# Optimization experiments

Hardware: AMD Instinct MI355X
Metric: run time of the kernel (lower is better)

## Reference

```python
"""Two layers of a hybrid diffusion / flow-matching backbone over latent tokens with a context prefix.

Inputs:
  x      (BATCH, SEQ, D_MODEL)      noisy latent tokens (flattened GRID_W-wide latent grid)
  c      (BATCH, D_MODEL)           per-sample conditioning vector (timestep + pooled condition)
  ctx    (BATCH, CTX_LEN, D_MODEL)  context tokens (un-noised prefix, no grid / no position)
  c_ctx  (D_MODEL,)                 learned constant modulation vector for context tokens
  per-layer parameters stacked on a leading DEPTH axis, plus a final RMSNorm gain.
Output:
  (BATCH, SEQ, D_MODEL) latent stream after the final RMSNorm.

Each layer: adaLN-modulated RMSNorm -> ONE combined input projection partitioned into
  [Fourier group | short-conv u, B, C | neighbourhood-attn q, k, v | 3 branch gate logits]
  -> three parallel token mixers (FNet 2-D DFT, gated short conv, 2-D neighbourhood attention
  that also reads all context keys in the same softmax) -> per-branch projection to D_MODEL
  -> per-channel sigmoid-gated sum -> ONE output projection -> adaLN-gated residual;
  then adaLN-modulated RMSNorm -> squared-ReLU MLP -> adaLN-gated residual.
Context tokens run through the same weights (modulated by c_ctx) and read only context tokens.
"""
import jax, jax.numpy as jnp
from jax import lax

D_MODEL = 1024
BATCH = 4
SEQ = 8192
DEPTH = 2

GRID_W = 64
CTX_LEN = 256
HEAD_DIM = 64
N_NA_HEADS = 8
NA_WIDTH = N_NA_HEADS * HEAD_DIM
N_FOURIER_GROUPS = 4
FOURIER_WIDTH = D_MODEL // 4
FOURIER_GROUP = FOURIER_WIDTH // N_FOURIER_GROUPS
CONV_WIDTH = D_MODEL // 4
CONV_K = 3
WIN_ROWS = 8
WIN_COLS = 16
MLP_HIDDEN = 4 * D_MODEL
N_BRANCHES = 3
N_MOD = 6
SPLIT_SIZES = (FOURIER_WIDTH, CONV_WIDTH, CONV_WIDTH, CONV_WIDTH, NA_WIDTH, NA_WIDTH, NA_WIDTH, D_MODEL, D_MODEL, D_MODEL)
IN_WIDTH = FOURIER_WIDTH + 3 * CONV_WIDTH + 3 * NA_WIDTH + N_BRANCHES * D_MODEL
KV_START = FOURIER_WIDTH + 3 * CONV_WIDTH + NA_WIDTH
KV_END = KV_START + 2 * NA_WIDTH
EPS = 1e-6
NEG = -1e30


def rmsnorm(x, g):
    xf = x.astype(jnp.float32)
    y = xf * lax.rsqrt(jnp.mean(xf * xf, axis=-1, keepdims=True) + EPS)
    return (y * g.astype(jnp.float32)).astype(x.dtype)


def modulate(h, shift, scale):
    return h * (1 + scale) + shift


def split_proj(p):
    parts, off = [], 0
    for s in SPLIT_SIZES:
        parts.append(p[..., off:off + s])
        off += s
    return parts


def to_heads(t):
    return t.reshape(t.shape[0], t.shape[1], N_NA_HEADS, HEAD_DIM)


def fourier_mix(u):
    b, n, _ = u.shape
    uf = u.astype(jnp.float32).reshape(b, n, N_FOURIER_GROUPS, FOURIER_GROUP)
    y = jnp.fft.fftn(uf, axes=(1, 3), norm="ortho").real
    return y.reshape(b, n, FOURIER_WIDTH).astype(u.dtype)


def short_conv(u, gate_b, gate_c, w):
    z = gate_c * u
    y = lax.conv_general_dilated(
        z, w[:, None, :].astype(z.dtype), window_strides=(1,),
        padding=((CONV_K // 2, CONV_K // 2),),
        dimension_numbers=("NWC", "WIO", "NWC"), feature_group_count=CONV_WIDTH)
    return gate_b * y


def neighbourhood_attention(q, k, v, k_ctx, v_ctx, rel_bias):
    b, n, _ = q.shape
    rows = n // GRID_W
    kr = min(WIN_ROWS, rows)
    kc = WIN_COLS
    grid = (b, rows, GRID_W, N_NA_HEADS, HEAD_DIM)
    q, k, v = q.reshape(grid), k.reshape(grid), v.reshape(grid)
    r = jnp.arange(rows)
    row_start = jnp.clip(r - kr // 2, 0, rows - kr)
    row_idx = row_start[:, None] + jnp.arange(kr)[None, :]
    k_rows = k[:, row_idx]
    v_rows = v[:, row_idx]
    cols = jnp.arange(GRID_W)
    col_start = jnp.clip(cols - kc // 2, 0, GRID_W - kc)
    col_in = (cols[None, :] >= col_start[:, None]) & (cols[None, :] < col_start[:, None] + kc)
    dr = row_idx - r[:, None] + (WIN_ROWS - 1)
    dc = jnp.clip(cols[None, :] - cols[:, None], -(WIN_COLS - 1), WIN_COLS - 1) + (WIN_COLS - 1)
    bias = rel_bias[:, dr[:, None, :, None], dc[None, :, None, :]].astype(jnp.float32)
    scale = HEAD_DIM ** -0.5
    s_win = jnp.einsum('brqhd,brikhd->bhrqik', q, k_rows).astype(jnp.float32) * scale + bias
    s_win = jnp.where(col_in[None, None, None, :, None, :], s_win, NEG)
    s_ctx = jnp.einsum('brqhd,bjhd->bhrqj', q, k_ctx).astype(jnp.float32) * scale
    n_win = kr * GRID_W
    logits = jnp.concatenate([s_win.reshape(b, N_NA_HEADS, rows, GRID_W, n_win), s_ctx], axis=-1)
    p = jax.nn.softmax(logits, axis=-1).astype(v.dtype)
    p_win = p[..., :n_win].reshape(s_win.shape)
    p_ctx = p[..., n_win:]
    out = (jnp.einsum('bhrqik,brikhd->brqhd', p_win, v_rows)
           + jnp.einsum('bhrqj,bjhd->brqhd', p_ctx, v_ctx))
    return out.reshape(b, n, NA_WIDTH)


def context_attention(q, k, v):
    b, l = q.shape[0], q.shape[1]
    s = jnp.einsum('blhd,bmhd->bhlm', q, k).astype(jnp.float32) * (HEAD_DIM ** -0.5)
    p = jax.nn.softmax(s, axis=-1).astype(v.dtype)
    return jnp.einsum('bhlm,bmhd->blhd', p, v).reshape(b, l, NA_WIDTH)


def merge_branches(f, cv, at, g_f, g_c, g_a, w_f, w_c, w_a, w_o):
    m = (jax.nn.sigmoid(g_f) * (f @ w_f) + jax.nn.sigmoid(g_c) * (cv @ w_c)
         + jax.nn.sigmoid(g_a) * (at @ w_a))
    return m @ w_o


def sq_relu_mlp(h, w1, w2):
    a = jax.nn.relu(h @ w1)
    return (a * a) @ w2


def setup_inputs(seed: int = 0) -> dict:
    key = jax.random.key(seed)
    ks = jax.random.split(key, 20)
    nrm = lambda k, shape, s: jax.random.normal(k, shape, jnp.float32) * s
    return {
        "x": nrm(ks[0], (BATCH, SEQ, D_MODEL), 1.0),
        "c": nrm(ks[1], (BATCH, D_MODEL), 1.0),
        "ctx": nrm(ks[2], (BATCH, CTX_LEN, D_MODEL), 1.0),
        "c_ctx": nrm(ks[3], (D_MODEL,), 1.0),
        "ada_w": nrm(ks[4], (DEPTH, D_MODEL, N_MOD * D_MODEL), 0.5 * D_MODEL ** -0.5),
        "ada_b": nrm(ks[5], (DEPTH, N_MOD * D_MODEL), 0.02),
        "norm1_g": 1.0 + nrm(ks[6], (DEPTH, D_MODEL), 0.02),
        "norm2_g": 1.0 + nrm(ks[7], (DEPTH, D_MODEL), 0.02),
        "w_in": nrm(ks[8], (DEPTH, D_MODEL, IN_WIDTH), D_MODEL ** -0.5),
        "conv_w": nrm(ks[9], (DEPTH, CONV_K, CONV_WIDTH), CONV_K ** -0.5),
        "rel_bias": nrm(ks[10], (DEPTH, N_NA_HEADS, 2 * WIN_ROWS - 1, 2 * WIN_COLS - 1), 0.1),
        "w_fourier": nrm(ks[11], (DEPTH, FOURIER_WIDTH, D_MODEL), FOURIER_WIDTH ** -0.5),
        "w_conv": nrm(ks[12], (DEPTH, CONV_WIDTH, D_MODEL), CONV_WIDTH ** -0.5),
        "w_attn": nrm(ks[13], (DEPTH, NA_WIDTH, D_MODEL), NA_WIDTH ** -0.5),
        "w_o": nrm(ks[14], (DEPTH, D_MODEL, D_MODEL), D_MODEL ** -0.5),
        "mlp_w1": nrm(ks[15], (DEPTH, D_MODEL, MLP_HIDDEN), D_MODEL ** -0.5),
        "mlp_w2": nrm(ks[16], (DEPTH, MLP_HIDDEN, D_MODEL), MLP_HIDDEN ** -0.5),
        "final_g": 1.0 + nrm(ks[17], (D_MODEL,), 0.02),
    }


def reference(x, c, ctx, c_ctx, ada_w, ada_b, norm1_g, norm2_g, w_in, conv_w, rel_bias,
              w_fourier, w_conv, w_attn, w_o, mlp_w1, mlp_w2, final_g):
    for l in range(DEPTH):
        last = l == DEPTH - 1
        mod = jax.nn.silu(c) @ ada_w[l] + ada_b[l]
        sh1, sc1, g1, sh2, sc2, g2 = [m[:, None, :] for m in jnp.split(mod, N_MOD, axis=-1)]
        mod_c = jax.nn.silu(c_ctx) @ ada_w[l] + ada_b[l]
        csh1, csc1, cg1, csh2, csc2, cg2 = jnp.split(mod_c, N_MOD, axis=-1)

        hc = modulate(rmsnorm(ctx, norm1_g[l]), csh1, csc1)
        if last:
            kv_c = hc @ w_in[l][:, KV_START:KV_END]
            k_c, v_c = to_heads(kv_c[..., :NA_WIDTH]), to_heads(kv_c[..., NA_WIDTH:])
        else:
            pc = split_proj(hc @ w_in[l])
            k_c, v_c = to_heads(pc[5]), to_heads(pc[6])

        hx = modulate(rmsnorm(x, norm1_g[l]), sh1, sc1)
        px = split_proj(hx @ w_in[l])
        f_x = fourier_mix(px[0])
        cv_x = short_conv(px[1], px[2], px[3], conv_w[l])
        at_x = neighbourhood_attention(px[4], px[5], px[6], k_c, v_c, rel_bias[l])
        x = x + g1 * merge_branches(f_x, cv_x, at_x, px[7], px[8], px[9],
                                    w_fourier[l], w_conv[l], w_attn[l], w_o[l])

        if not last:
            f_c = fourier_mix(pc[0])
            cv_c = short_conv(pc[1], pc[2], pc[3], conv_w[l])
            at_c = context_attention(to_heads(pc[4]), k_c, v_c)
            ctx = ctx + cg1 * merge_branches(f_c, cv_c, at_c, pc[7], pc[8], pc[9],
                                             w_fourier[l], w_conv[l], w_attn[l], w_o[l])

        x = x + g2 * sq_relu_mlp(modulate(rmsnorm(x, norm2_g[l]), sh2, sc2), mlp_w1[l], mlp_w2[l])
        if not last:
            ctx = ctx + cg2 * sq_relu_mlp(modulate(rmsnorm(ctx, norm2_g[l]), csh2, csc2),
                                          mlp_w1[l], mlp_w2[l])
    return rmsnorm(x, final_g)
```

## Files before the change

### kernel.hip

```cpp
#include <hip/hip_runtime.h>
#include <cstdio>
#include <cstdint>

#ifndef MK_MULTI
#define MK_MULTI 0
#endif

namespace pg8 {
#define PG8_LAS __attribute__((address_space(3)))
typedef unsigned short bf16_t;
typedef short bf16x8 __attribute__((ext_vector_type(8)));
typedef float f32x4 __attribute__((ext_vector_type(4)));
typedef unsigned u32x4 __attribute__((ext_vector_type(4)));
constexpr int BM = 256, BK = 64, HALF = 128, HTB = HALF * BK * 2, STAGE_BYTES = 8 * HTB, NXCD = 8, WGM = 8;

__host__ __device__ __forceinline__ int lds_byte(int r, int c) { const int st = (r >> 4) * 2 + (c >> 5), rr = r & 15, cc = c & 31, ob = rr * 64 + cc * 2; return st * 1024 + (ob ^ (((ob >> 9) & 1) << 5)); }
__host__ __device__ __forceinline__ void stage_rc(int b, int& R, int& C) { const int st = b / 1024, sb = b % 1024, swz = sb ^ (((sb >> 9) & 1) << 5); R = (st >> 1) * 16 + swz / 64; C = (st & 1) * 32 + (swz % 64) / 2; }
__host__ __device__ __forceinline__ int perm32(int rho) { const int n = rho >> 4, i = rho & 15; return 8 * (i >> 2) + 4 * n + (i & 3); }

struct Unit { int pm, pn, br; };

template <int REP> struct StaticOrder {
    int nM, nN, nwg, G, c;
    __device__ void init(int M, int N, int G_, int c_) { nM = M / BM; nN = N / BM; nwg = nM * nN; G = G_; c = c_; }
    __device__ __forceinline__ bool next(int i, Unit& u) const {
        const int it = i / REP; u.br = i - it * REP;
        const long L = (long)it * G + c; if (L >= nwg) return false;
        int wgid = (int)L; { const int q = nwg / NXCD, r = nwg % NXCD, xcd = wgid % NXCD, off = wgid / NXCD; wgid = (xcd < r ? xcd * (q + 1) : r * (q + 1) + (xcd - r) * q) + off; }
        const int nig = WGM * nN, gid = wgid / nig, fm = gid * WGM, gsz = (nM - fm) < WGM ? (nM - fm) : WGM;
        u.pm = fm + ((wgid % nig) % gsz); u.pn = (wgid % nig) / gsz; return true;
    }
};

template <bool MERGE> struct Prob {
    const bf16_t* A; const bf16_t* Bt; int lda, ldb, K;
    __device__ __forceinline__ int nt(const Unit& u) const { if (MERGE) return u.br == 2 ? 8 : 4; return K / BK; }
    __device__ __forceinline__ int koff(const Unit& u) const { if (MERGE) return u.br * 256; return 0; }
    __device__ __forceinline__ const char* a(const Unit& u) const { return (const char*)(A + (size_t)u.pm * BM * lda + koff(u)); }
    __device__ __forceinline__ const char* b(const Unit& u) const { return (const char*)(Bt + (size_t)u.pn * BM * ldb + koff(u)); }
};

__device__ __forceinline__ unsigned cvt_pk_bf16(float lo, float hi) { unsigned r; asm volatile("v_cvt_pk_bf16_f32 %0, %1, %2" : "=v"(r) : "v"(lo), "v"(hi)); return r; }

template <class Epi, class Sched, class PROB>
__device__ __forceinline__ void gemm_phase(PG8_LAS unsigned char* lds, const PROB P, const Sched& S, const Epi& E) {
    int tid = threadIdx.x; asm volatile("" : "+v"(tid));
    const int wid = __builtin_amdgcn_readfirstlane(tid >> 6), lane = tid & 63, wr = wid >> 2, wc = wid & 3, fr = lane & 15, fq = lane >> 4;
    unsigned voffA[2], voffB[2];
#pragma unroll
    for (int i = 0; i < 2; ++i) { int R, C; stage_rc(tid * 16 + i * 8192, R, C); const int Rb = Epi::PERM ? ((R & ~31) + perm32(R & 31)) : R;
        voffA[i] = (unsigned)(R * P.lda + C) * 2u; voffB[i] = (unsigned)(Rb * P.ldb + C) * 2u; }
    const size_t kstep = (size_t)(BK * 2);
    const size_t hstepA = (size_t)HALF * P.lda * 2, hstepB = (size_t)HALF * P.ldb * 2;
    const unsigned ldsw = (unsigned)wid * 1024u;
    const int aoff = lds_byte(wr * 64 + fr, fq * 8), boff = lds_byte(wc * 32 + fr, fq * 8);
#define PG8_SA(b, h) (((b) * 2 + (h)) * HTB)
// ... 303 lines not shown
    for (int item = C.bx; item < 2 * 8 * 12; item += C.G) {
        const int l = item / 96, rem = item % 96, kc = rem / 12, jb = rem % 12;
        __syncthreads();
        for (int e = C.tid; e < 5 * 128; e += NTHR) { const int g = e >> 7, k = kc * 128 + (e & 127); const float v = g < 4 ? cvec[g * DM + k] : cctx[k]; sl[e] = v / (1.0f + __expf(-v)); }
        __syncthreads();
        const int j = jb * 512 + C.tid; float a0 = 0.f, a1 = 0.f, a2 = 0.f, a3 = 0.f, a4 = 0.f;
        const float* wp = ada_w + ((size_t)l * DM + kc * 128) * NMOD + j;
#pragma unroll 4
        for (int k = 0; k < 128; ++k) { const float w = wp[(size_t)k * NMOD]; a0 += sl[k] * w; a1 += sl[128 + k] * w; a2 += sl[256 + k] * w; a3 += sl[384 + k] * w; a4 += sl[512 + k] * w; }
        float* pp = modp + ((size_t)(l * 8 + kc) * 5) * NMOD + j;
        pp[0] = a0; pp[NMOD] = a1; pp[2 * NMOD] = a2; pp[3 * NMOD] = a3; pp[4 * NMOD] = a4;
    }
    for (int m = C.gt; m < 8192; m += C.NGT) { float s, c; sincospif((float)m * (1.0f / 4096.0f), &s, &c); tw[m] = make_float2(c, s); }
}
__device__ __forceinline__ void ph_mod_reduce(const Ctx& C) {
    const float* ada_b = ARGF(A_ADAB); const float* modp = WSP(float, WS_MODP); float* mod = WSP(float, WS_MOD);
    for (int e = C.gt; e < 2 * 5 * NMOD; e += C.NGT) { const int l = e / (5 * NMOD), r = e % (5 * NMOD), j = r % NMOD; float s = ada_b[l * NMOD + j];
#pragma unroll
        for (int kc = 0; kc < 8; ++kc) s += modp[(size_t)(l * 8 + kc) * 5 * NMOD + r];
        mod[e] = s; }
}
__device__ __forceinline__ void ph_weights(const Ctx& C, int l) {
    LAS float* scr = (LAS float*)(C.lds + C.wave * 16384);
    const int lane = C.lane;
    const float* Win = ARGF(A_WIN) + (size_t)l * DM * NIN_ORIG;
    bf16* win_t = WSP(bf16, WS_WIN); bf16* wm_t = WSP(bf16, WS_WM);
    constexpr int I_IN = (DM / 64) * ((NIN_ORIG - 256) / 32), I_F = (256 / 64) * (DM / 32), I_A = (512 / 64) * (DM / 32), I_O = (DM / 64) * (DM / 32), I_1 = (DM / 64) * (FF / 32), I_2 = (FF / 64) * (DM / 32);
    constexpr int NITEMS = I_IN + 2 * I_F + I_A + I_O + I_1 + I_2;
    for (int it = C.gw; it < NITEMS; it += C.NGW) {
        int r = it;
        if (r < I_IN) { transpose_item(Win + 256, NIN_ORIG, NIN_ORIG - 256, win_t, DM, 512, 0, scr, r, lane); continue; } r -= I_IN;
        if (r < I_F) { transpose_item(ARGF(A_WF) + (size_t)l * 256 * DM, DM, DM, wm_t, DM, 0, 0, scr, r, lane); continue; } r -= I_F;
        if (r < I_F) { transpose_item(ARGF(A_WC) + (size_t)l * 256 * DM, DM, DM, wm_t, DM, 0, 256, scr, r, lane); continue; } r -= I_F;
        if (r < I_A) { transpose_item(ARGF(A_WA) + (size_t)l * 512 * DM, DM, DM, wm_t, DM, 0, 512, scr, r, lane); continue; } r -= I_A;
        if (r < I_O) { transpose_item(ARGF(A_WO) + (size_t)l * DM * DM, DM, DM, WSP(bf16, WS_WO), DM, 0, 0, scr, r, lane); continue; } r -= I_O;
        if (r < I_1) { transpose_item(ARGF(A_W1) + (size_t)l * DM * FF, FF, FF, WSP(bf16, WS_W1), DM, 0, 0, scr, r, lane); continue; } r -= I_1;
        transpose_item(ARGF(A_W2) + (size_t)l * FF * DM, DM, DM, WSP(bf16, WS_W2), FF, 0, 0, scr, r, lane);
    }
    for (int it = C.gw; it < 4 * 32; it += C.NGW) {
        const int g = it >> 5, k0 = (it & 31) * 32, kl = lane & 31, pq = lane >> 5;
        LAS float* tile = scr;
        LAS float* ct = scr + 32 * 65;
        { float s, c; sincospif((float)lane * (1.0f / 32.0f), &s, &c); ct[lane] = c; ct[64 + lane] = s; }
#pragma unroll 8
        for (int kk = 0; kk < 32; ++kk) tile[kk * 65 + lane] = Win[(size_t)(k0 + kk) * NIN_ORIG + g * 64 + lane];
        LDS_WAIT(); asm volatile("" ::: "memory");
        for (int kc = 0; kc < 64; ++kc) { float p = 0.f;
#pragma unroll 8
            for (int c = 0; c < 64; ++c) p += tile[kl * 65 + c] * ct[pq * 64 + ((c * kc) & 63)];
            win_t[(size_t)(pq * 256 + g * 64 + kc) * DM + k0 + kl] = (bf16)f2bf(p); }
        LDS_WAIT(); asm volatile("" ::: "memory");
    }
}
__device__ __forceinline__ void ph_norm(const Ctx& C, const float* xl, const float* xc, const float* gn, const float* shb  , bf16* dst) {
    const int lane = C.lane;
    for (int row = C.gw; row < MT; row += C.NGW) {
        const bool isc = row >= ML; const int grp = isc ? 4 : (row >> 13);
        const float* xr = isc ? xc + (size_t)(row - ML) * DM : xl + (size_t)row * DM;
        f32x4 v[4]; float s2 = 0.f;
#pragma unroll
        for (int j = 0; j < 4; ++j) { v[j] = *(const f32x4*)(xr + 4 * lane + 256 * j); s2 += (v[j].x * v[j].x + v[j].y * v[j].y) + (v[j].z * v[j].z + v[j].w * v[j].w); }
        const float rstd = 1.0f / sqrtf(wave_sum(s2) * (1.0f / DM) + EPS);
        const float* sh = shb + grp * NMOD; const float* sc = sh + DM;
#pragma unroll
        for (int j = 0; j < 4; ++j) { const int c0 = 4 * lane + 256 * j; const f32x4 gg = *(const f32x4*)(gn + c0), s1 = *(const f32x4*)(sc + c0), h1 = *(const f32x4*)(sh + c0);
            const f32x4 y = (v[j] * rstd * gg) * (s1 + 1.0f) + h1;
            v2u o; o.x = pk2(y.x, y.y); o.y = pk2(y.z, y.w); *(v2u*)(dst + (size_t)row * DM + c0) = o; }
    }
}
__device__ __forceinline__ void ph_mixers(const Ctx& C, int l) {
    const float2* tw = WSP(const float2, WS_TW); const bf16* pxa = WSP(const bf16, WS_PXA); bf16* mix = WSP(bf16, WS_HX);
    const int lane = C.lane;
    for (int e = C.gt; e < NB * 256 * 256; e += C.NGT) {
        const int kc = e & 255, k = (e >> 8) & 255, bb = e >> 16;
        const bf16* src = pxa + ((size_t)ML + bb * 256) * NPXA + kc; float y = 0.f;
#pragma unroll 4
        for (int n = 0; n < 256; ++n) { const float2 w = tw[((n * k) & 255) * 32]; y += bf2f(src[(size_t)n * NPXA + OFF_P]) * w.x - bf2f(src[(size_t)n * NPXA + OFF_Q]) * w.y; }
        mix[((size_t)ML + bb * 256 + k) * DM + kc] = (bf16)f2bf(y * (1.0f / 128.0f));
    }
    const float* cw = ARGF(A_CONVW) + l * 3 * 256;
    for (int e = C.gt; e < MT * 32; e += C.NGT) {
        const int row = e >> 5, ch = (e & 31) * 8;
        const int pos = row < ML ? (row & (SEQ - 1)) : ((row - ML) & 255), len = row < ML ? SEQ : 256;
        const bf16* pr = pxa + (size_t)row * NPXA;
        const v4u u1 = *(const v4u*)(pr + OFF_CU + ch), c1 = *(const v4u*)(pr + OFF_CC + ch), b1 = *(const v4u*)(pr + OFF_CB + ch);
        v4u u0 = (v4u){0, 0, 0, 0}, c0 = u0, u2 = u0, c2 = u0;
        if (pos > 0) { u0 = *(const v4u*)(pr - NPXA + OFF_CU + ch); c0 = *(const v4u*)(pr - NPXA + OFF_CC + ch); }
        if (pos < len - 1) { u2 = *(const v4u*)(pr + NPXA + OFF_CU + ch); c2 = *(const v4u*)(pr + NPXA + OFF_CC + ch); }
        float o[8];
#pragma unroll
        for (int j = 0; j < 4; ++j) {
            const unsigned a0 = u0[j], d0 = c0[j], a1 = u1[j], d1 = c1[j], a2 = u2[j], d2 = c2[j], bb = b1[j];
            const int cA = ch + 2 * j, cB = cA + 1;
            o[2 * j] = bflo(bb) * (cw[cA] * bflo(a0) * bflo(d0) + cw[256 + cA] * bflo(a1) * bflo(d1) + cw[512 + cA] * bflo(a2) * bflo(d2));
            o[2 * j + 1] = bfhi(bb) * (cw[cB] * bfhi(a0) * bfhi(d0) + cw[256 + cB] * bfhi(a1) * bfhi(d1) + cw[512 + cB] * bfhi(a2) * bfhi(d2));
        }
        v4u w; w.x = pk2(o[0], o[1]); w.y = pk2(o[2], o[3]); w.z = pk2(o[4], o[5]); w.w = pk2(o[6], o[7]);
        *(v4u*)(mix + (size_t)row * DM + 256 + ch) = w;
    }
}

typedef short bf16x8_t __attribute__((ext_vector_type(8)));
typedef short v4i16_t __attribute__((ext_vector_type(4)));
constexpr int AT_KW = 0, AT_VW = 73728, AT_BT = 147456;
__device__ __forceinline__ void attn_tile(LAS unsigned char* lds, const int (&ka)[2][2], const int (&va)[2][4], int rowoff, const bf16x8_t (&qf)[2],
                                          const LAS float* brow  , const int (&dc)[2][4], unsigned vmask, f32x4 (&o)[4], float& m, float& l) {
    constexpr float SC = 0.18033688011112042f;
    f32x4 s[2];
#pragma unroll
    for (int t = 0; t < 2; ++t) { s[t] = (f32x4){0.f, 0.f, 0.f, 0.f};
#pragma unroll
        for (int ks = 0; ks < 2; ++ks) { const bf16x8_t kf = *(const LAS bf16x8_t*)(lds + ka[t][ks] + rowoff); s[t] = __builtin_amdgcn_mfma_f32_16x16x32_bf16(kf, qf[ks], s[t], 0, 0, 0); } }
    float tmax = -1e30f;
#pragma unroll
    for (int t = 0; t < 2; ++t)
#pragma unroll
        for (int i = 0; i < 4; ++i) { float v = s[t][i] * SC; if (brow) { v += brow[dc[t][i]]; if (!((vmask >> (t * 4 + i)) & 1u)) v = -1e30f; } s[t][i] = v; tmax = fmaxf(tmax, v); }
    tmax = fmaxf(tmax, __shfl_xor(tmax, 16)); tmax = fmaxf(tmax, __shfl_xor(tmax, 32));
    const float mn = fmaxf(m, tmax), alpha = __builtin_amdgcn_exp2f(m - mn); m = mn;
    float ps = 0.f;
#pragma unroll
    for (int t = 0; t < 2; ++t)
#pragma unroll
        for (int i = 0; i < 4; ++i) { const float p = __builtin_amdgcn_exp2f(s[t][i] - mn); s[t][i] = p; ps += p; }
    l = l * alpha + ps;
    v4u pw; pw.x = pg8::cvt_pk_bf16(s[0][0], s[0][1]); pw.y = pg8::cvt_pk_bf16(s[0][2], s[0][3]); pw.z = pg8::cvt_pk_bf16(s[1][0], s[1][1]); pw.w = pg8::cvt_pk_bf16(s[1][2], s[1][3]);
    const bf16x8_t pf = __builtin_bit_cast(bf16x8_t, pw);
#pragma unroll
    for (int db = 0; db < 4; ++db) {
        const v4i16_t lo = __builtin_amdgcn_ds_read_tr16_b64_v4i16((LAS v4i16_t*)(lds + va[0][db] + rowoff));
        const v4i16_t hi = __builtin_amdgcn_ds_read_tr16_b64_v4i16((LAS v4i16_t*)(lds + va[1][db] + rowoff));
        const bf16x8_t vf = (bf16x8_t){lo[0], lo[1], lo[2], lo[3], hi[0], hi[1], hi[2], hi[3]};
        o[db] = o[db] * alpha;
        o[db] = __builtin_amdgcn_mfma_f32_16x16x32_bf16(vf, pf, o[db], 0, 0, 0);
    }
}
__device__ __forceinline__ void attn_addr(int kc0off, int li, int fq, int (&ka)[2][2], int (&va)[2][4]) {
#pragma unroll
    for (int t = 0; t < 2; ++t) {
        const int rk = kc0off + 16 * t + li;
#pragma unroll
        for (int ks = 0; ks < 2; ++ks) ka[t][ks] = AT_KW + rk * 128 + (((4 * ks + fq) ^ ((rk >> 1) & 7)) * 16);
        const int rv = kc0off + 16 * t + 4 * fq + (li >> 2), p = li & 3;
#pragma unroll
        for (int db = 0; db < 4; ++db) va[t][db] = AT_VW + rv * 128 + (((2 * db + (p >> 1)) ^ (((rv >> 1) & 3) << 1)) * 16) + (p & 1) * 8;
    }
}

__device__ __forceinline__ size_t zt_off(int b) { return b < 2 ? WS_TB + (size_t)b * 8 * MiB : (b == 2 ? (size_t)502 * MiB : WS_WIN); }
__device__ __forceinline__ void ph_t1(const Ctx& C) {
    const bf16* pxa = WSP(const bf16, WS_PXA); const int lane = C.lane;
    LAS unsigned short* tile = (LAS unsigned short*)(C.lds + C.wave * 9216);
    for (int it = C.gw; it < 4 * 2 * 128 * 4; it += C.NGW) {
        const int kcb = it & 3, n2 = (it >> 2) & 127, pq = (it >> 9) & 1, b = it >> 10;
#pragma unroll
        for (int i = 0; i < 8; ++i) { const int q = i * 64 + lane, n1 = q >> 3, cc = q & 7;
            const v4u v = *(const v4u*)(pxa + ((size_t)b * SEQ + n1 * 128 + n2) * NPXA + pq * 256 + kcb * 64 + cc * 8);
            *(LAS v4u*)(tile + n1 * 72 + cc * 8) = v; }
        LDS_WAIT(); asm volatile("" ::: "memory");
        bf16* zt = WSP(bf16, zt_off(b)) + ((size_t)(pq * 256 + kcb * 64 + lane) * SEQ + n2 * 64);
#pragma unroll
        for (int c = 0; c < 8; ++c) { v4u o;
            o.x = (unsigned)tile[(8 * c + 0) * 72 + lane] | ((unsigned)tile[(8 * c + 1) * 72 + lane] << 16); o.y = (unsigned)tile[(8 * c + 2) * 72 + lane] | ((unsigned)tile[(8 * c + 3) * 72 + lane] << 16);
            o.z = (unsigned)tile[(8 * c + 4) * 72 + lane] | ((unsigned)tile[(8 * c + 5) * 72 + lane] << 16); o.w = (unsigned)tile[(8 * c + 6) * 72 + lane] | ((unsigned)tile[(8 * c + 7) * 72 + lane] << 16);
            *(v4u*)(zt + 8 * c) = o; }
        LDS_WAIT(); asm volatile("" ::: "memory");
    }
}
typedef float f32x16 __attribute__((ext_vector_type(16)));
constexpr int FT_C64 = 0, FT_S64 = 9216, FT_C128 = 18432, FT_S128 = FT_C128 + 34816, FT_TW = FT_S128 + 34816;
static_assert(FT_TW + 65536 <= LDSCTL_OFF, "fft lds");
__device__ __forceinline__ int crow16(int r, int h) { return (r & 3) + 8 * (r >> 2) + 4 * h; }
__device__ __forceinline__ void ph_fft(const Ctx& C) {
    LAS unsigned char* lds = C.lds; const int tid = C.tid, lane = C.lane, w = C.wave, h = lane >> 5, c = lane & 31;
    const float2* tw = WSP(const float2, WS_TW); bf16* mix = WSP(bf16, WS_HX);
    { LAS float* twl = (LAS float*)(lds + FT_TW);
      for (int m = tid; m < 8192; m += NTHR) { const float2 v = tw[m]; twl[2 * m] = v.x; twl[2 * m + 1] = v.y; }
      LAS unsigned short* c64 = (LAS unsigned short*)(lds + FT_C64); LAS unsigned short* s64 = (LAS unsigned short*)(lds + FT_S64);
      for (int e = tid; e < 4096; e += NTHR) { const int k1 = e >> 6, n1 = e & 63; const float2 v = tw[((n1 * k1) & 63) * 128]; c64[k1 * 72 + n1] = (unsigned short)f2bf(v.x); s64[k1 * 72 + n1] = (unsigned short)f2bf(v.y); }
      LAS unsigned short* c128 = (LAS unsigned short*)(lds + FT_C128); LAS unsigned short* s128 = (LAS unsigned short*)(lds + FT_S128);
      for (int e = tid; e < 16384; e += NTHR) { const int k2 = e >> 7, p = e & 127, q = p & 15, n2 = (p & ~15) + (q & 3) + ((q >> 2) & 1) * 8 + ((q >> 3) & 1) * 4;
          const float2 v = tw[((n2 * k2) & 127) * 64]; c128[k2 * 136 + p] = (unsigned short)f2bf(v.x); s128[k2 * 136 + p] = (unsigned short)f2bf(v.y); }
    }
    __syncthreads();
    const int kb = w >> 2, k1 = 32 * kb + c;
    for (int sq = C.bx * 4 + (w & 3); sq < NB * 256; sq += C.G * 4) {
        const int b = sq >> 8, kc = sq & 255;
        const bf16* zp = WSP(const bf16, zt_off(b)) + (size_t)kc * SEQ; const bf16* zq = zp + (size_t)256 * SEQ;
        f32x16 acc[4];
#pragma unroll
        for (int rb2 = 0; rb2 < 4; ++rb2) acc[rb2] = (f32x16){};
#pragma unroll 1
        for (int rb = 0; rb < 4; ++rb) {
            const int n2 = 32 * rb + c;
            f32x16 xr = {}, xi = {};
#pragma unroll
            for (int ks = 0; ks < 4; ++ks) {
                const bf16x8_t cf = *(const LAS bf16x8_t*)(lds + FT_C64 + (k1 * 72 + 16 * ks + 8 * h) * 2), sf = *(const LAS bf16x8_t*)(lds + FT_S64 + (k1 * 72 + 16 * ks + 8 * h) * 2);
                const bf16x8_t pf = *(const bf16x8_t*)(zp + n2 * 64 + 16 * ks + 8 * h), qf = *(const bf16x8_t*)(zq + n2 * 64 + 16 * ks + 8 * h);
                const v4u t = __builtin_bit_cast(v4u, qf) ^ 0x80008000u; const bf16x8_t qn = __builtin_bit_cast(bf16x8_t, t);
                xr = __builtin_amdgcn_mfma_f32_32x32x16_bf16(pf, cf, xr, 0, 0, 0); xi = __builtin_amdgcn_mfma_f32_32x32x16_bf16(pf, sf, xi, 0, 0, 0);
                xi = __builtin_amdgcn_mfma_f32_32x32x16_bf16(qf, cf, xi, 0, 0, 0); xr = __builtin_amdgcn_mfma_f32_32x32x16_bf16(qn, sf, xr, 0, 0, 0); }
            bf16x8_t bre[2], bim[2];
            const LAS float* twb = (const LAS float*)(lds + FT_TW) + 2 * ((32 * rb + 4 * h) * k1);
#pragma unroll
            for (int sblk = 0; sblk < 2; ++sblk) {
                float tr[8], ti[8];
#pragma unroll
                for (int r8 = 0; r8 < 8; ++r8) { const int r = 8 * sblk + r8; const LAS float* t = twb + 2 * (crow16(r, 0) * k1); const float tc = t[0], ts = t[1];
                    tr[r8] = xr[r] * tc - xi[r] * ts; ti[r8] = -(xr[r] * ts + xi[r] * tc); }
                v4u a, bq;
                a.x = pg8::cvt_pk_bf16(tr[0], tr[1]); a.y = pg8::cvt_pk_bf16(tr[2], tr[3]); a.z = pg8::cvt_pk_bf16(tr[4], tr[5]); a.w = pg8::cvt_pk_bf16(tr[6], tr[7]);
                bq.x = pg8::cvt_pk_bf16(ti[0], ti[1]); bq.y = pg8::cvt_pk_bf16(ti[2], ti[3]); bq.z = pg8::cvt_pk_bf16(ti[4], ti[5]); bq.w = pg8::cvt_pk_bf16(ti[6], ti[7]);
                bre[sblk] = __builtin_bit_cast(bf16x8_t, a); bim[sblk] = __builtin_bit_cast(bf16x8_t, bq); }
#pragma unroll
            for (int rb2 = 0; rb2 < 4; ++rb2) {
                const int k2 = 32 * rb2 + c;
#pragma unroll
                for (int sblk = 0; sblk < 2; ++sblk) {
                    const bf16x8_t ac = *(const LAS bf16x8_t*)(lds + FT_C128 + (k2 * 136 + 32 * rb + 16 * sblk + 8 * h) * 2), as = *(const LAS bf16x8_t*)(lds + FT_S128 + (k2 * 136 + 32 * rb + 16 * sblk + 8 * h) * 2);
                    acc[rb2] = __builtin_amdgcn_mfma_f32_32x32x16_bf16(ac, bre[sblk], acc[rb2], 0, 0, 0); acc[rb2] = __builtin_amdgcn_mfma_f32_32x32x16_bf16(as, bim[sblk], acc[rb2], 0, 0, 0); }
            }
        }
        bf16* op = mix + ((size_t)b * SEQ + k1 + 256 * h) * DM + kc;
#pragma unroll
        for (int rb2 = 0; rb2 < 4; ++rb2)
#pragma unroll
            for (int r = 0; r < 16; ++r) op[(size_t)(64 * (32 * rb2 + crow16(r, 0))) * DM] = (bf16)f2bf(acc[rb2][r] * 0.001381067932f);
    }
}
__device__ __forceinline__ void ph_attn(const Ctx& C, int l) {
    const bf16* pxa = WSP(const bf16, WS_PXA); bf16* mix = WSP(bf16, WS_HX);
    const float* rb = ARGF(A_RELB) + (size_t)l * 8 * 15 * 31;
    LAS unsigned char* lds = C.lds; LAS float* biasT = (LAS float*)(lds + AT_BT);
    const int lane = C.lane, w = C.wave, fq = lane >> 4, li = lane & 15, tid = C.tid;
    const int nunits = 2048 + (l == 0 ? 64 : 0);
    for (int u = C.bx; u < nunits; u += C.G) {
        const bool isc = u >= 2048;
        int b, h, rp; if (!isc) { b = u >> 9; h = (u >> 6) & 7; rp = u & 63; } else { const int v = u - 2048; b = v >> 4; h = (v >> 1) & 7; rp = v & 1; }
        __syncthreads();
        for (int e = tid; e < 465; e += NTHR) biasT[e] = rb[h * 465 + e] * 1.4426950408889634f;
        const int R0 = min(max(2 * rp - 4, 0), 120);
        if (!isc) {
            for (int p = w; p < 72; p += 8) {
                const int tokl = p * 8 + (lane >> 3), lr = tokl >> 6, col = tokl & 63, gr = min(R0 + lr, 127), cp = lane & 7;
                const bf16* src = pxa + ((size_t)b * SEQ + gr * 64 + col) * NPXA + h * 64;
                __builtin_amdgcn_global_load_lds((const unsigned*)(src + OFF_K + ((cp ^ ((tokl >> 1) & 7)) * 8)), (LAS unsigned*)(lds + AT_KW + p * 1024), 16, 0, 0);
                __builtin_amdgcn_global_load_lds((const unsigned*)(src + OFF_V + ((cp ^ (((tokl >> 1) & 3) << 1)) * 8)), (LAS unsigned*)(lds + AT_VW + p * 1024), 16, 0, 0);
            }
        }
        int r = 0, qc = 0; size_t token;
        if (!isc) { r = 2 * rp + (w >> 2); qc = 16 * (w & 3) + li; token = (size_t)b * SEQ + r * 64 + qc; }
        else token = (size_t)ML + b * 256 + rp * 128 + 16 * w + li;
        bf16x8_t qf[2];
#pragma unroll
        for (int ks = 0; ks < 2; ++ks) qf[ks] = *(const bf16x8_t*)(pxa + token * NPXA + OFF_QQ + h * 64 + 32 * ks + 8 * fq);
        f32x4 o[4]; float m = -1e30f, lsum = 0.f;
#pragma unroll
        for (int db = 0; db < 4; ++db) o[db] = (f32x4){0.f, 0.f, 0.f, 0.f};
        int ka[2][2], va[2][4], dc[2][4];
        asm volatile("s_waitcnt vmcnt(0)" ::: "memory");
        __syncthreads();
        if (!isc) {
            const int cb = w & 3, kc0 = cb == 0 ? 0 : cb == 1 ? 8 : cb == 2 ? 24 : 32;
            attn_addr(kc0, li, fq, ka, va);
            const int csq = min(max(qc - 8, 0), 48); unsigned vmask = 0u;
#pragma unroll
            for (int t = 0; t < 2; ++t)
#pragma unroll
                for (int i = 0; i < 4; ++i) { const int kcol = kc0 + 16 * t + 4 * fq + i; if (kcol >= csq && kcol < csq + 16) vmask |= 1u << (t * 4 + i); dc[t][i] = min(max(kcol - qc + 15, 0), 30); }
            const int rsr = min(max(r - 4, 0), 120), lr0 = rsr - R0;
            for (int j = 0; j < 8; ++j) {
                const int dr = rsr + j - r + 7;
                attn_tile(lds, ka, va, (lr0 + j) * 8192, qf, biasT + dr * 31, dc, vmask, o, m, lsum);
            }
        }
        __syncthreads();
        for (int p = w; p < 32; p += 8) {
            const int tokl = p * 8 + (lane >> 3), cp = lane & 7;
            const bf16* src = pxa + ((size_t)ML + b * 256 + tokl) * NPXA + h * 64;
            __builtin_amdgcn_global_load_lds((const unsigned*)(src + OFF_K + ((cp ^ ((tokl >> 1) & 7)) * 8)), (LAS unsigned*)(lds + AT_KW + p * 1024), 16, 0, 0);
            __builtin_amdgcn_global_load_lds((const unsigned*)(src + OFF_V + ((cp ^ (((tokl >> 1) & 3) << 1)) * 8)), (LAS unsigned*)(lds + AT_VW + p * 1024), 16, 0, 0);
        }
        attn_addr(0, li, fq, ka, va);
        asm volatile("s_waitcnt vmcnt(0)" ::: "memory");
        __syncthreads();
        for (int ct = 0; ct < 8; ++ct) attn_tile(lds, ka, va, ct * 4096, qf, (const LAS float*)nullptr, dc, 0xffu, o, m, lsum);
        lsum += __shfl_xor(lsum, 16); lsum += __shfl_xor(lsum, 32);
        const float inv = 1.0f / lsum;
        bf16* op = mix + token * DM + 512 + h * 64 + 4 * fq;
#pragma unroll
        for (int db = 0; db < 4; ++db) { v2u ov; ov.x = pk2(o[db][0] * inv, o[db][1] * inv); ov.y = pk2(o[db][2] * inv, o[db][3] * inv); *(v2u*)(op + 16 * db) = ov; }
    }
}
__device__ __forceinline__ void ph_final(const Ctx& C) {
    float* out = (float*)(GAS float*)ldarg(C, A_OUT); const float* fg = ARGF(A_FG); const int lane = C.lane;
    for (int row = C.gw; row < ML; row += C.NGW) {
        float* xr = out + (size_t)row * DM;
        f32x4 v[4]; float s2 = 0.f;
#pragma unroll
        for (int j = 0; j < 4; ++j) { v[j] = *(const f32x4*)(xr + 4 * lane + 256 * j); s2 += (v[j].x * v[j].x + v[j].y * v[j].y) + (v[j].z * v[j].z + v[j].w * v[j].w); }
        const float rstd = 1.0f / sqrtf(wave_sum(s2) * (1.0f / DM) + EPS);
#pragma unroll
        for (int j = 0; j < 4; ++j) { const int c0 = 4 * lane + 256 * j; const f32x4 gg = *(const f32x4*)(fg + c0); *(f32x4*)(xr + c0) = v[j] * rstd * gg; }
    }
}

struct Args { const void* p[A_NARGS]; int ph_lo, ph_hi; };

__global__ void __launch_bounds__(NTHR, 2) fwd_kernel(Args args) {
    extern __shared__ __attribute__((aligned(16))) unsigned char lds_raw[];
    Ctx C;
    C.lds = (LAS unsigned char*)lds_raw;
    C.tid = threadIdx.x; C.lane = C.tid & 63; C.wave = __builtin_amdgcn_readfirstlane(C.tid >> 6);
    C.G = gridDim.x; C.bx = blockIdx.x;
    C.gw = C.bx * NWAVES + C.wave; C.NGW = C.G * NWAVES; C.gt = C.bx * NTHR + C.tid; C.NGT = C.G * NTHR;
    for (int u = C.tid; u < (LDS_BYTES - LDSCTL_OFF) / 4; u += NTHR) ((LAS unsigned*)(C.lds + LDSCTL_OFF))[u] = 0u;
    __syncthreads();
    if (C.tid < A_NARGS) ((LAS unsigned long long*)(C.lds + LARGS_OFF))[C.tid] = (unsigned long long)args.p[C.tid];
    __syncthreads();
    volatile LAS unsigned* MISC = (volatile LAS unsigned*)(C.lds + MISC_OFF);
    gu32* ctl = (gu32*)WSP(unsigned, WS_CTL);
    XcdBarrier bar; bar.bar = (unsigned*)(ctl + CW_BAR); bar.x = 0; bar.st = nullptr;
    if (!MK_MULTI) bar = xcd_barrier_post((unsigned*)(ctl + CW_BAR), MISC + 8);
    const int lo = args.ph_lo, hi = args.ph_hi;

    const Ctx C0 = C;
    for (int step = lo; step < hi; ++step) {
        Ctx C = C0;
        asm volatile("" : "+v"(C.tid), "+v"(C.lane), "+v"(C.gt), "+s"(C.wave), "+s"(C.bx), "+s"(C.G), "+s"(C.gw), "+s"(C.NGW), "+s"(C.NGT));
        const int ls = step - 2, l = ls >= NS ? 1 : 0, k = (step < 2) ? -1 - step : (step == NSTEPS - 1 ? 100 : ls - l * NS);
        if (k == -1) ph_mod_partial(C);
        else if (k == -2) ph_mod_reduce(C);
        else if (k == 0) {
            ph_weights(C, l);
            const float* modl = WSP(const float, WS_MOD) + (size_t)l * 5 * NMOD;
            ph_norm(C, l == 0 ? ARGF(A_X) : ARGF(A_OUT), l == 0 ? ARGF(A_CTX) : WSP(const float, WS_CTXX), ARGF(A_N1G) + l * DM, modl, WSP(bf16, WS_HX));
        } else if (k == 1) {
            pg8::Prob<false> P{WSP(const bf16, WS_HX), WSP(const bf16, WS_WIN), DM, DM, DM}; pg8::StaticOrder<1> S; S.init(MT, NIN, C.G, C.bx);
            EpiIn E{WSP(bf16, WS_PXA), WSP(bf16, WS_PXG)};
            pg8::gemm_phase(C.lds, P, S, E);
        } else if (k == 2) {
            ph_t1(C); ph_mixers(C, l); ph_attn(C, l);
        } else if (k == 3) {
            ph_fft(C);
        } else if (k == 4) {
            pg8::Prob<true> P{WSP(const bf16, WS_HX), WSP(const bf16, WS_WM), DM, DM, DM}; pg8::StaticOrder<3> S; S.init(MT, DM, C.G, C.bx);
            EpiMerge E{WSP(bf16, WS_M), WSP(const bf16, WS_PXG)};
            pg8::gemm_phase(C.lds, P, S, E);
        } else if (k == 5) {
            pg8::Prob<false> P{WSP(const bf16, WS_M), WSP(const bf16, WS_WO), DM, DM, DM}; pg8::StaticOrder<1> S; S.init(MT, DM, C.G, C.bx);
            EpiRes E{l == 0 ? ARGF(A_X) : ARGF(A_OUT), l == 0 ? ARGF(A_CTX) : WSP(const float, WS_CTXX), (float*)(GAS float*)ldarg(C, A_OUT), WSP(float, WS_CTXX), WSP(const float, WS_MOD) + (size_t)l * 5 * NMOD + 2 * DM};
            pg8::gemm_phase(C.lds, P, S, E);
        } else if (k == 6) {
            const float* modl = WSP(const float, WS_MOD) + (size_t)l * 5 * NMOD;
            ph_norm(C, ARGF(A_OUT), WSP(const float, WS_CTXX), ARGF(A_N2G) + l * DM, modl + 3 * DM, WSP(bf16, WS_HX));
        } else if (k == 7) {
            pg8::Prob<false> P{WSP(const bf16, WS_HX), WSP(const bf16, WS_W1), DM, DM, DM}; pg8::StaticOrder<1> S; S.init(MT, FF, C.G, C.bx);
            EpiAct E{WSP(bf16, WS_ACT)};
            pg8::gemm_phase(C.lds, P, S, E);
        } else if (k == 8) {
            pg8::Prob<false> P{WSP(const bf16, WS_ACT), WSP(const bf16, WS_W2), FF, FF, FF}; pg8::StaticOrder<1> S; S.init(MT, DM, C.G, C.bx);
            EpiRes E{ARGF(A_OUT), WSP(const float, WS_CTXX), (float*)(GAS float*)ldarg(C, A_OUT), WSP(float, WS_CTXX), WSP(const float, WS_MOD) + (size_t)l * 5 * NMOD + 5 * DM};
            pg8::gemm_phase(C.lds, P, S, E);
        } else ph_final(C);
        if (step + 1 < hi) { if (MK_MULTI) { if (C.tid == 0) __hip_atomic_store(ctl + CW_TMO, 0xBADu, RLX_AGENT); } else xcd_barrier(bar); }
    }
}

extern "C" void kernel_launch(void* const* d_in, const int* in_sizes, int n_in, void* d_out, int out_size, void* d_ws, size_t ws_size, hipStream_t stream) {
    static int grid = 0;
    if (grid == 0) {
        if (n_in != 18 || out_size != ML * DM || ws_size < WS_END) { fprintf(stderr, "kernel_launch: unexpected shapes (n_in %d out %d ws %zu)\n", n_in, out_size, ws_size); grid = -1; return; }
        int dev = 0, cus = 0;
        if (hipGetDevice(&dev) != hipSuccess || hipDeviceGetAttribute(&cus, hipDeviceAttributeMultiprocessorCount, dev) != hipSuccess) { grid = -1; return; }
        if (hipFuncSetAttribute((const void*)fwd_kernel, hipFuncAttributeMaxDynamicSharedMemorySize, LDS_BYTES) != hipSuccess) { fprintf(stderr, "kernel_launch: hipFuncSetAttribute failed\n"); grid = -1; return; }
        int per_cu = 0;
        if (hipOccupancyMaxActiveBlocksPerMultiprocessor(&per_cu, (const void*)fwd_kernel, NTHR, LDS_BYTES) != hipSuccess || per_cu < 1) fprintf(stderr, "kernel_launch: occupancy query reports %d\n", per_cu);
        (void)hipGetLastError();
        grid = cus;
    }
    if (grid < 0) return;
    (void)hipMemsetAsync((char*)d_ws + WS_CTL, 0, CTL_ZERO_BYTES, stream);
    Args a{};
    for (int i = 0; i < 18; ++i) a.p[i] = d_in[i];
    a.p[A_OUT] = d_out; a.p[A_WS] = d_ws;
#if MK_MULTI
    for (int s = 0; s < NSTEPS; ++s) { a.ph_lo = s; a.ph_hi = s + 1; hipLaunchKernelGGL(fwd_kernel, dim3(grid), dim3(NTHR), LDS_BYTES, stream, a); }
#else
    a.ph_lo = 0; a.ph_hi = NSTEPS; hipLaunchKernelGGL(fwd_kernel, dim3(grid), dim3(NTHR), LDS_BYTES, stream, a);
#endif
}
```

Before: 4.039 ms.

## Skip last-layer context work, restructure FFT twiddles and stores, add phase probe

In the last layer, the per-layer GEMM, norm and conv phases now cover only latent rows, because context output is never used there. The context Fourier mix runs only in layer 0 and computes two output frequencies per wave to reuse loads, and the conv weights are loaded as vectors. The FFT phase builds its twiddles from two small LDS tables instead of staging the full table, uses an XCD-aware work order, and stages outputs through LDS so global writes are coalesced, at the cost of extra block barriers. A compile-time probe macro for repeating phases is also added and is off by default.

```diff
diff --git a/kernel.hip b/kernel.hip
--- a/kernel.hip
+++ b/kernel.hip
@@ -2,6 +2,11 @@
 #include <cstdio>
 #include <cstdint>
 
+#ifndef PROBE_K
+#define PROBE_K -99
+#define PROBE_N 1
+#define PROBE_SUB 7
+#endif
 #ifndef MK_MULTI
 #define MK_MULTI 0
 #endif
@@ -411,9 +416,9 @@
         LDS_WAIT(); asm volatile("" ::: "memory");
     }
 }
-__device__ __forceinline__ void ph_norm(const Ctx& C, const float* xl, const float* xc, const float* gn, const float* shb  , bf16* dst) {
+__device__ __forceinline__ void ph_norm(const Ctx& C, const float* xl, const float* xc, const float* gn, const float* shb  , bf16* dst, int nrows) {
     const int lane = C.lane;
-    for (int row = C.gw; row < MT; row += C.NGW) {
+    for (int row = C.gw; row < nrows; row += C.NGW) {
         const bool isc = row >= ML; const int grp = isc ? 4 : (row >> 13);
         const float* xr = isc ? xc + (size_t)(row - ML) * DM : xl + (size_t)row * DM;
         f32x4 v[4]; float s2 = 0.f;
@@ -430,15 +435,21 @@
 __device__ __forceinline__ void ph_mixers(const Ctx& C, int l) {
     const float2* tw = WSP(const float2, WS_TW); const bf16* pxa = WSP(const bf16, WS_PXA); bf16* mix = WSP(bf16, WS_HX);
     const int lane = C.lane;
-    for (int e = C.gt; e < NB * 256 * 256; e += C.NGT) {
-        const int kc = e & 255, k = (e >> 8) & 255, bb = e >> 16;
-        const bf16* src = pxa + ((size_t)ML + bb * 256) * NPXA + kc; float y = 0.f;
-#pragma unroll 4
-        for (int n = 0; n < 256; ++n) { const float2 w = tw[((n * k) & 255) * 32]; y += bf2f(src[(size_t)n * NPXA + OFF_P]) * w.x - bf2f(src[(size_t)n * NPXA + OFF_Q]) * w.y; }
-        mix[((size_t)ML + bb * 256 + k) * DM + kc] = (bf16)f2bf(y * (1.0f / 128.0f));
+    if (l == 0) {
+        for (int it = C.gw; it < NB * 4 * 128; it += C.NGW) {
+            const int kp = it & 127, kcb = (it >> 7) & 3, bb = it >> 9, k0 = 2 * kp, kc = kcb * 64 + lane;
+            const bf16* src = pxa + ((size_t)ML + bb * 256) * NPXA + kc; float y0 = 0.f, y1 = 0.f;
+#pragma unroll 8
+            for (int n = 0; n < 256; ++n) { const float p = bf2f(src[(size_t)n * NPXA + OFF_P]), q = bf2f(src[(size_t)n * NPXA + OFF_Q]);
+                const float2 w0 = tw[((n * k0) & 255) * 32], w1 = tw[((n * (k0 + 1)) & 255) * 32];
+                y0 += p * w0.x - q * w0.y; y1 += p * w1.x - q * w1.y; }
+            mix[((size_t)ML + bb * 256 + k0) * DM + kc] = (bf16)f2bf(y0 * (1.0f / 128.0f));
+            mix[((size_t)ML + bb * 256 + k0 + 1) * DM + kc] = (bf16)f2bf(y1 * (1.0f / 128.0f));
+        }
     }
     const float* cw = ARGF(A_CONVW) + l * 3 * 256;
-    for (int e = C.gt; e < MT * 32; e += C.NGT) {
+    const int nrows = l == 0 ? MT : ML;
+    for (int e = C.gt; e < nrows * 32; e += C.NGT) {
         const int row = e >> 5, ch = (e & 31) * 8;
         const int pos = row < ML ? (row & (SEQ - 1)) : ((row - ML) & 255), len = row < ML ? SEQ : 256;
         const bf16* pr = pxa + (size_t)row * NPXA;
@@ -446,13 +457,15 @@
         v4u u0 = (v4u){0, 0, 0, 0}, c0 = u0, u2 = u0, c2 = u0;
         if (pos > 0) { u0 = *(const v4u*)(pr - NPXA + OFF_CU + ch); c0 = *(const v4u*)(pr - NPXA + OFF_CC + ch); }
         if (pos < len - 1) { u2 = *(const v4u*)(pr + NPXA + OFF_CU + ch); c2 = *(const v4u*)(pr + NPXA + OFF_CC + ch); }
-        float o[8];
+        float o[8]; float w0[8], w1[8], w2[8];
+        { const f32x4 t0 = *(const f32x4*)(cw + ch), t1 = *(const f32x4*)(cw + ch + 4), t2 = *(const f32x4*)(cw + 256 + ch), t3 = *(const f32x4*)(cw + 256 + ch + 4), t4 = *(const f32x4*)(cw + 512 + ch), t5 = *(const f32x4*)(cw + 512 + ch + 4);
+#pragma unroll
+          for (int j = 0; j < 4; ++j) { w0[j] = t0[j]; w0[4 + j] = t1[j]; w1[j] = t2[j]; w1[4 + j] = t3[j]; w2[j] = t4[j]; w2[4 + j] = t5[j]; } }
 #pragma unroll
         for (int j = 0; j < 4; ++j) {
             const unsigned a0 = u0[j], d0 = c0[j], a1 = u1[j], d1 = c1[j], a2 = u2[j], d2 = c2[j], bb = b1[j];
-            const int cA = ch + 2 * j, cB = cA + 1;
-            o[2 * j] = bflo(bb) * (cw[cA] * bflo(a0) * bflo(d0) + cw[256 + cA] * bflo(a1) * bflo(d1) + cw[512 + cA] * bflo(a2) * bflo(d2));
-            o[2 * j + 1] = bfhi(bb) * (cw[cB] * bfhi(a0) * bfhi(d0) + cw[256 + cB] * bfhi(a1) * bfhi(d1) + cw[512 + cB] * bfhi(a2) * bfhi(d2));
+            o[2 * j] = bflo(bb) * (w0[2 * j] * bflo(a0) * bflo(d0) + w1[2 * j] * bflo(a1) * bflo(d1) + w2[2 * j] * bflo(a2) * bflo(d2));
+            o[2 * j + 1] = bfhi(bb) * (w0[2 * j + 1] * bfhi(a0) * bfhi(d0) + w1[2 * j + 1] * bfhi(a1) * bfhi(d1) + w2[2 * j + 1] * bfhi(a2) * bfhi(d2));
         }
         v4u w; w.x = pk2(o[0], o[1]); w.y = pk2(o[2], o[3]); w.z = pk2(o[4], o[5]); w.w = pk2(o[6], o[7]);
         *(v4u*)(mix + (size_t)row * DM + 256 + ch) = w;
@@ -527,24 +540,27 @@
     }
 }
 typedef float f32x16 __attribute__((ext_vector_type(16)));
-constexpr int FT_C64 = 0, FT_S64 = 9216, FT_C128 = 18432, FT_S128 = FT_C128 + 34816, FT_TW = FT_S128 + 34816;
-static_assert(FT_TW + 65536 <= LDSCTL_OFF, "fft lds");
+constexpr int FT_C64 = 0, FT_S64 = 9216, FT_C128 = 18432, FT_S128 = FT_C128 + 34816, FT_TA = FT_S128 + 34816, FT_TR = FT_TA + 4096, FT_ST = FT_TR + 8192;
+static_assert(FT_ST + 32768 <= LDSCTL_OFF, "fft lds");
 __device__ __forceinline__ int crow16(int r, int h) { return (r & 3) + 8 * (r >> 2) + 4 * h; }
 __device__ __forceinline__ void ph_fft(const Ctx& C) {
     LAS unsigned char* lds = C.lds; const int tid = C.tid, lane = C.lane, w = C.wave, h = lane >> 5, c = lane & 31;
     const float2* tw = WSP(const float2, WS_TW); bf16* mix = WSP(bf16, WS_HX);
-    { LAS float* twl = (LAS float*)(lds + FT_TW);
-      for (int m = tid; m < 8192; m += NTHR) { const float2 v = tw[m]; twl[2 * m] = v.x; twl[2 * m + 1] = v.y; }
-      LAS unsigned short* c64 = (LAS unsigned short*)(lds + FT_C64); LAS unsigned short* s64 = (LAS unsigned short*)(lds + FT_S64);
+    { LAS unsigned short* c64 = (LAS unsigned short*)(lds + FT_C64); LAS unsigned short* s64 = (LAS unsigned short*)(lds + FT_S64);
+#pragma unroll 8
       for (int e = tid; e < 4096; e += NTHR) { const int k1 = e >> 6, n1 = e & 63; const float2 v = tw[((n1 * k1) & 63) * 128]; c64[k1 * 72 + n1] = (unsigned short)f2bf(v.x); s64[k1 * 72 + n1] = (unsigned short)f2bf(v.y); }
       LAS unsigned short* c128 = (LAS unsigned short*)(lds + FT_C128); LAS unsigned short* s128 = (LAS unsigned short*)(lds + FT_S128);
+#pragma unroll 8
       for (int e = tid; e < 16384; e += NTHR) { const int k2 = e >> 7, p = e & 127, q = p & 15, n2 = (p & ~15) + (q & 3) + ((q >> 2) & 1) * 8 + ((q >> 3) & 1) * 4;
           const float2 v = tw[((n2 * k2) & 127) * 64]; c128[k2 * 136 + p] = (unsigned short)f2bf(v.x); s128[k2 * 136 + p] = (unsigned short)f2bf(v.y); }
+      LAS float* ta = (LAS float*)(lds + FT_TA); LAS float* trt = (LAS float*)(lds + FT_TR);
+      { const int e = tid, g = e >> 6, kk = e & 63; const float2 v = tw[(32 * (g >> 1) + 4 * (g & 1)) * kk]; ta[2 * e] = v.x; ta[2 * e + 1] = v.y; }
+      for (int e = tid; e < 1024; e += NTHR) { const int r = e >> 6, kk = e & 63; const float2 v = tw[crow16(r, 0) * kk]; trt[2 * e] = v.x; trt[2 * e + 1] = v.y; }
     }
     __syncthreads();
-    const int kb = w >> 2, k1 = 32 * kb + c;
-    for (int sq = C.bx * 4 + (w & 3); sq < NB * 256; sq += C.G * 4) {
-        const int b = sq >> 8, kc = sq & 255;
+    const int vcu = (C.G % 8 == 0) ? (C.bx % 8) * (C.G / 8) + C.bx / 8 : C.bx;
+    for (int it = vcu; it < 256; it += C.G) {
+        const int kb = it & 1, kcg = (it >> 1) & 31, b = it >> 6, kc = kcg * 8 + w, k1 = 32 * kb + c;
         const bf16* zp = WSP(const bf16, zt_off(b)) + (size_t)kc * SEQ; const bf16* zq = zp + (size_t)256 * SEQ;
         f32x16 acc[4];
 #pragma unroll
@@ -561,12 +577,13 @@
                 xr = __builtin_amdgcn_mfma_f32_32x32x16_bf16(pf, cf, xr, 0, 0, 0); xi = __builtin_amdgcn_mfma_f32_32x32x16_bf16(pf, sf, xi, 0, 0, 0);
                 xi = __builtin_amdgcn_mfma_f32_32x32x16_bf16(qf, cf, xi, 0, 0, 0); xr = __builtin_amdgcn_mfma_f32_32x32x16_bf16(qn, sf, xr, 0, 0, 0); }
             bf16x8_t bre[2], bim[2];
-            const LAS float* twb = (const LAS float*)(lds + FT_TW) + 2 * ((32 * rb + 4 * h) * k1);
+            const LAS float* tap = (const LAS float*)(lds + FT_TA) + 2 * ((rb * 2 + h) * 64 + k1); const float ac_ = tap[0], as_ = tap[1];
+            const LAS float* trp = (const LAS float*)(lds + FT_TR) + 2 * k1;
 #pragma unroll
             for (int sblk = 0; sblk < 2; ++sblk) {
                 float tr[8], ti[8];
 #pragma unroll
-                for (int r8 = 0; r8 < 8; ++r8) { const int r = 8 * sblk + r8; const LAS float* t = twb + 2 * (crow16(r, 0) * k1); const float tc = t[0], ts = t[1];
+                for (int r8 = 0; r8 < 8; ++r8) { const int r = 8 * sblk + r8; const float rc = trp[128 * r], rs = trp[128 * r + 1]; const float tc = ac_ * rc - as_ * rs, ts = ac_ * rs + as_ * rc;
                     tr[r8] = xr[r] * tc - xi[r] * ts; ti[r8] = -(xr[r] * ts + xi[r] * tc); }
                 v4u a, bq;
                 a.x = pg8::cvt_pk_bf16(tr[0], tr[1]); a.y = pg8::cvt_pk_bf16(tr[2], tr[3]); a.z = pg8::cvt_pk_bf16(tr[4], tr[5]); a.w = pg8::cvt_pk_bf16(tr[6], tr[7]);
@@ -581,11 +598,18 @@
                     acc[rb2] = __builtin_amdgcn_mfma_f32_32x32x16_bf16(ac, bre[sblk], acc[rb2], 0, 0, 0); acc[rb2] = __builtin_amdgcn_mfma_f32_32x32x16_bf16(as, bim[sblk], acc[rb2], 0, 0, 0); }
             }
         }
-        bf16* op = mix + ((size_t)b * SEQ + k1 + 256 * h) * DM + kc;
-#pragma unroll
-        for (int rb2 = 0; rb2 < 4; ++rb2)
-#pragma unroll
-            for (int r = 0; r < 16; ++r) op[(size_t)(64 * (32 * rb2 + crow16(r, 0))) * DM] = (bf16)f2bf(acc[rb2][r] * 0.001381067932f);
+#pragma unroll
+        for (int rb2 = 0; rb2 < 4; ++rb2) {
+            LAS unsigned short* st = (LAS unsigned short*)(lds + FT_ST + (rb2 & 1) * 16384);
+#pragma unroll
+            for (int r = 0; r < 16; ++r) st[((crow16(r, h) * 32 + c) * 8) + w] = (unsigned short)f2bf(acc[rb2][r] * 0.001381067932f);
+            LDS_WAIT(); __syncthreads();
+#pragma unroll
+            for (int j = 0; j < 2; ++j) { const int idx = tid + 512 * j, k2l = idx >> 5, k1l = idx & 31;
+                const v4u v = *(const LAS v4u*)(st + idx * 8);
+                *(v4u*)(mix + ((size_t)b * SEQ + 32 * kb + k1l + 64 * (32 * rb2 + k2l)) * DM + kcg * 8) = v; }
+        }
+        __syncthreads();
     }
 }
 __device__ __forceinline__ void ph_attn(const Ctx& C, int l) {
@@ -686,44 +710,50 @@
 
     const Ctx C0 = C;
     for (int step = lo; step < hi; ++step) {
+        const int ls = step - 2, l = ls >= NS ? 1 : 0, k = (step < 2) ? -1 - step : (step == NSTEPS - 1 ? 100 : ls - l * NS);
+        const int nrep = (PROBE_K != -99 && k == PROBE_K) ? PROBE_N : 1;
+        for (int rep = 0; rep < nrep; ++rep) {
         Ctx C = C0;
         asm volatile("" : "+v"(C.tid), "+v"(C.lane), "+v"(C.gt), "+s"(C.wave), "+s"(C.bx), "+s"(C.G), "+s"(C.gw), "+s"(C.NGW), "+s"(C.NGT));
-        const int ls = step - 2, l = ls >= NS ? 1 : 0, k = (step < 2) ? -1 - step : (step == NSTEPS - 1 ? 100 : ls - l * NS);
         if (k == -1) ph_mod_partial(C);
         else if (k == -2) ph_mod_reduce(C);
         else if (k == 0) {
             ph_weights(C, l);
             const float* modl = WSP(const float, WS_MOD) + (size_t)l * 5 * NMOD;
-            ph_norm(C, l == 0 ? ARGF(A_X) : ARGF(A_OUT), l == 0 ? ARGF(A_CTX) : WSP(const float, WS_CTXX), ARGF(A_N1G) + l * DM, modl, WSP(bf16, WS_HX));
+            ph_norm(C, l == 0 ? ARGF(A_X) : ARGF(A_OUT), l == 0 ? ARGF(A_CTX) : WSP(const float, WS_CTXX), ARGF(A_N1G) + l * DM, modl, WSP(bf16, WS_HX), MT);
         } else if (k == 1) {
             pg8::Prob<false> P{WSP(const bf16, WS_HX), WSP(const bf16, WS_WIN), DM, DM, DM}; pg8::StaticOrder<1> S; S.init(MT, NIN, C.G, C.bx);
             EpiIn E{WSP(bf16, WS_PXA), WSP(bf16, WS_PXG)};
             pg8::gemm_phase(C.lds, P, S, E);
         } else if (k == 2) {
-            ph_t1(C); ph_mixers(C, l); ph_attn(C, l);
+            const int sub = rep == 0 ? 7 : PROBE_SUB;
+            if (sub & 1) ph_t1(C);
+            if (sub & 2) ph_mixers(C, l);
+            if (sub & 4) ph_attn(C, l);
         } else if (k == 3) {
             ph_fft(C);
         } else if (k == 4) {
-            pg8::Prob<true> P{WSP(const bf16, WS_HX), WSP(const bf16, WS_WM), DM, DM, DM}; pg8::StaticOrder<3> S; S.init(MT, DM, C.G, C.bx);
+            pg8::Prob<true> P{WSP(const bf16, WS_HX), WSP(const bf16, WS_WM), DM, DM, DM}; pg8::StaticOrder<3> S; S.init(l == 0 ? MT : ML, DM, C.G, C.bx);
             EpiMerge E{WSP(bf16, WS_M), WSP(const bf16, WS_PXG)};
             pg8::gemm_phase(C.lds, P, S, E);
         } else if (k == 5) {
-            pg8::Prob<false> P{WSP(const bf16, WS_M), WSP(const bf16, WS_WO), DM, DM, DM}; pg8::StaticOrder<1> S; S.init(MT, DM, C.G, C.bx);
+            pg8::Prob<false> P{WSP(const bf16, WS_M), WSP(const bf16, WS_WO), DM, DM, DM}; pg8::StaticOrder<1> S; S.init(l == 0 ? MT : ML, DM, C.G, C.bx);
             EpiRes E{l == 0 ? ARGF(A_X) : ARGF(A_OUT), l == 0 ? ARGF(A_CTX) : WSP(const float, WS_CTXX), (float*)(GAS float*)ldarg(C, A_OUT), WSP(float, WS_CTXX), WSP(const float, WS_MOD) + (size_t)l * 5 * NMOD + 2 * DM};
             pg8::gemm_phase(C.lds, P, S, E);
         } else if (k == 6) {
             const float* modl = WSP(const float, WS_MOD) + (size_t)l * 5 * NMOD;
-            ph_norm(C, ARGF(A_OUT), WSP(const float, WS_CTXX), ARGF(A_N2G) + l * DM, modl + 3 * DM, WSP(bf16, WS_HX));
+            ph_norm(C, ARGF(A_OUT), WSP(const float, WS_CTXX), ARGF(A_N2G) + l * DM, modl + 3 * DM, WSP(bf16, WS_HX), l == 0 ? MT : ML);
         } else if (k == 7) {
-            pg8::Prob<false> P{WSP(const bf16, WS_HX), WSP(const bf16, WS_W1), DM, DM, DM}; pg8::StaticOrder<1> S; S.init(MT, FF, C.G, C.bx);
+            pg8::Prob<false> P{WSP(const bf16, WS_HX), WSP(const bf16, WS_W1), DM, DM, DM}; pg8::StaticOrder<1> S; S.init(l == 0 ? MT : ML, FF, C.G, C.bx);
             EpiAct E{WSP(bf16, WS_ACT)};
             pg8::gemm_phase(C.lds, P, S, E);
         } else if (k == 8) {
-            pg8::Prob<false> P{WSP(const bf16, WS_ACT), WSP(const bf16, WS_W2), FF, FF, FF}; pg8::StaticOrder<1> S; S.init(MT, DM, C.G, C.bx);
+            pg8::Prob<false> P{WSP(const bf16, WS_ACT), WSP(const bf16, WS_W2), FF, FF, FF}; pg8::StaticOrder<1> S; S.init(l == 0 ? MT : ML, DM, C.G, C.bx);
             EpiRes E{ARGF(A_OUT), WSP(const float, WS_CTXX), (float*)(GAS float*)ldarg(C, A_OUT), WSP(float, WS_CTXX), WSP(const float, WS_MOD) + (size_t)l * 5 * NMOD + 5 * DM};
             pg8::gemm_phase(C.lds, P, S, E);
         } else ph_final(C);
-        if (step + 1 < hi) { if (MK_MULTI) { if (C.tid == 0) __hip_atomic_store(ctl + CW_TMO, 0xBADu, RLX_AGENT); } else xcd_barrier(bar); }
+        if (step + 1 < hi || rep + 1 < nrep) { if (MK_MULTI) { if (C.tid == 0) __hip_atomic_store(ctl + CW_TMO, 0xBADu, RLX_AGENT); } else xcd_barrier(bar); }
+        }
     }
 }
 
```

Measured after the change: 3.460 ms. 1.17x faster.
